# Kernel tuning notes

Hardware: AMD Instinct MI355X
Metric: run time of the kernel (lower is better)

The kernel has to match this reference:

```python
"""Hybrid bidirectional encoder trunk (Hymba-style parallel head groups).

Each layer applies a pre-RMSNorm mixing sub-layer and then a pre-RMSNorm channel sub-layer. In the mixing sub-layer, ONE combined input projection is split into:
  * 4 head groups of a chunked gMLP spatial-gating unit: u * (W_s v + b), with a full 128x128 position-mixing matrix per group inside each 128-token chunk;
  * 4 heads of multi-head latent attention: low-rank q / kv latents and a shared decoupled rotary key, over all positions in both directions.
The group outputs are RMS-normalised, concatenated and passed through ONE output projection. The channel sub-layer is a dense squared-ReLU MLP. The trunk ends with a final RMSNorm.

Inputs:  x_prompt (BATCH, SEQ, D_MODEL), x_sample (DEC_BATCH, DEC_SEQ, D_MODEL), plus weights stacked over DEPTH.
Outputs: (y_prompt (BATCH, SEQ, D_MODEL), y_sample (DEC_BATCH, DEC_SEQ, D_MODEL)).
"""
import jax, jax.numpy as jnp
from jax import lax

D_MODEL = 1024
BATCH = 8
SEQ = 4096
DEPTH = 1
DEC_BATCH = 32
DEC_SEQ = 2048

MIX_WIDTH = D_MODEL
A_WIDTH = MIX_WIDTH // 2
A_HEADS = 4
A_HEAD_DIM = A_WIDTH // A_HEADS
CHUNK = 128
B_HEADS = 4
NOPE_DIM = 128
ROPE_DIM = 64
V_DIM = 128
QK_DIM = NOPE_DIM + ROPE_DIM
B_WIDTH = B_HEADS * V_DIM
Q_RANK = 384
KV_RANK = 256
IN_COLS = 2 * A_WIDTH + Q_RANK + KV_RANK + ROPE_DIM
D_FF = 4 * D_MODEL
Q_BLOCK = 128
ROPE_BASE = 10000.0
EPS = 1e-6
ATTN_SCALE = QK_DIM ** -0.5


def rms_norm(x, g):
    xf = x.astype(jnp.float32)
    y = xf * lax.rsqrt(jnp.mean(xf * xf, axis=-1, keepdims=True) + EPS)
    return (y * g.astype(jnp.float32)).astype(x.dtype)


def rope_tables(seq):
    inv = 1.0 / (ROPE_BASE ** (jnp.arange(0, ROPE_DIM, 2, dtype=jnp.float32) / ROPE_DIM))
    ang = jnp.arange(seq, dtype=jnp.float32)[:, None] * inv[None, :]
    return jnp.cos(ang), jnp.sin(ang)


def apply_rope(x, cos, sin):
    x1, x2 = jnp.split(x.astype(jnp.float32), 2, axis=-1)
    c = cos[None, :, None, :]
    s = sin[None, :, None, :]
    return jnp.concatenate([x1 * c - x2 * s, x1 * s + x2 * c], axis=-1).astype(x.dtype)


def chunked_spatial_gating(u, v, sgu_norm, w_spatial, b_spatial):
    bsz, seq, _ = u.shape
    n_chunks = seq // CHUNK
    v = rms_norm(v.reshape(bsz, seq, A_HEADS, A_HEAD_DIM), sgu_norm.reshape(A_HEADS, A_HEAD_DIM))
    v = v.reshape(bsz, n_chunks, CHUNK, A_HEADS, A_HEAD_DIM)
    s = jnp.einsum('hpq,bcqhd->bcphd', w_spatial, v) + b_spatial.T[None, None, :, :, None]
    return u * s.reshape(bsz, seq, A_WIDTH)


def latent_attention(c_q, c_kv, k_rope, q_norm, w_uq, kv_norm, w_ukv, cos, sin):
    bsz, seq, _ = c_q.shape
    q = jnp.einsum('bsr,rn->bsn', rms_norm(c_q, q_norm), w_uq).reshape(bsz, seq, B_HEADS, QK_DIM)
    kv = jnp.einsum('bsr,rn->bsn', rms_norm(c_kv, kv_norm), w_ukv).reshape(bsz, seq, B_HEADS, NOPE_DIM + V_DIM)
    q_nope, q_pe = q[..., :NOPE_DIM], q[..., NOPE_DIM:]
    k_nope, v = kv[..., :NOPE_DIM], kv[..., NOPE_DIM:]
    q_pe = apply_rope(q_pe, cos, sin)
    k_pe = apply_rope(k_rope[:, :, None, :], cos, sin)
    q = jnp.concatenate([q_nope, q_pe], axis=-1) * ATTN_SCALE
    k = jnp.concatenate([k_nope, jnp.broadcast_to(k_pe, (bsz, seq, B_HEADS, ROPE_DIM))], axis=-1)
    q_blocks = q.reshape(bsz, seq // Q_BLOCK, Q_BLOCK, B_HEADS, QK_DIM).transpose(1, 0, 2, 3, 4)

    def attend(qb):
        sc = jnp.einsum('bqhd,bkhd->bhqk', qb, k).astype(jnp.float32)
        p = jax.nn.softmax(sc, axis=-1).astype(v.dtype)
        return jnp.einsum('bhqk,bkhd->bqhd', p, v)

    o = lax.map(attend, q_blocks)
    return o.transpose(1, 0, 2, 3, 4).reshape(bsz, seq, B_WIDTH)


def encoder_layer(x, norm_mix, w_in, sgu_norm, w_spatial, b_spatial, q_norm, w_uq, kv_norm, w_ukv,
                  out_norm_a, out_norm_b, w_out, norm_ffn, w_ff1, w_ff2, cos, sin):
    h = rms_norm(x, norm_mix)
    z = jnp.einsum('bsd,dn->bsn', h, w_in)
    uv = jax.nn.gelu(z[..., :2 * A_WIDTH])
    u, v = uv[..., :A_WIDTH], uv[..., A_WIDTH:]
    o = 2 * A_WIDTH
    c_q = z[..., o:o + Q_RANK]
    o = o + Q_RANK
    c_kv = z[..., o:o + KV_RANK]
    o = o + KV_RANK
    k_rope = z[..., o:o + ROPE_DIM]
    y_a = chunked_spatial_gating(u, v, sgu_norm, w_spatial, b_spatial)
    y_b = latent_attention(c_q, c_kv, k_rope, q_norm, w_uq, kv_norm, w_ukv, cos, sin)
    y = jnp.concatenate([rms_norm(y_a, out_norm_a), rms_norm(y_b, out_norm_b)], axis=-1)
    x = x + jnp.einsum('bsm,md->bsd', y, w_out)
    h = rms_norm(x, norm_ffn)
    f = jnp.square(jax.nn.relu(jnp.einsum('bsd,df->bsf', h, w_ff1)))
    return x + jnp.einsum('bsf,fd->bsd', f, w_ff2)


def run_trunk(x, norm_mix, w_in, sgu_norm, w_spatial, b_spatial, q_norm, w_uq, kv_norm, w_ukv,
              out_norm_a, out_norm_b, w_out, norm_ffn, w_ff1, w_ff2, norm_final):
    cos, sin = rope_tables(x.shape[1])
    for l in range(DEPTH):
        x = encoder_layer(x, norm_mix[l], w_in[l], sgu_norm[l], w_spatial[l], b_spatial[l],
                          q_norm[l], w_uq[l], kv_norm[l], w_ukv[l], out_norm_a[l], out_norm_b[l],
                          w_out[l], norm_ffn[l], w_ff1[l], w_ff2[l], cos, sin)
    return rms_norm(x, norm_final)


def setup_inputs(seed: int = 0) -> dict:
    key = jax.random.key(seed)
    ks = jax.random.split(key, 20)
    f32 = jnp.float32

    def nrm(k, shape, scale):
        return jax.random.normal(k, shape, dtype=f32) * scale

    def gain(k, shape):
        return 1.0 + 0.02 * jax.random.normal(k, shape, dtype=f32)

    L = DEPTH
    return {
        "x_prompt": jax.random.normal(ks[0], (BATCH, SEQ, D_MODEL), dtype=f32),
        "x_sample": jax.random.normal(ks[1], (DEC_BATCH, DEC_SEQ, D_MODEL), dtype=f32),
        "norm_mix": gain(ks[2], (L, D_MODEL)),
        "w_in": nrm(ks[3], (L, D_MODEL, IN_COLS), D_MODEL ** -0.5),
        "sgu_norm": gain(ks[4], (L, A_WIDTH)),
        "w_spatial": nrm(ks[5], (L, A_HEADS, CHUNK, CHUNK), CHUNK ** -0.5),
        "b_spatial": 1.0 + 0.1 * jax.random.normal(ks[6], (L, A_HEADS, CHUNK), dtype=f32),
        "q_norm": gain(ks[7], (L, Q_RANK)),
        "w_uq": nrm(ks[8], (L, Q_RANK, B_HEADS * QK_DIM), Q_RANK ** -0.5),
        "kv_norm": gain(ks[9], (L, KV_RANK)),
        "w_ukv": nrm(ks[10], (L, KV_RANK, B_HEADS * (NOPE_DIM + V_DIM)), KV_RANK ** -0.5),
        "out_norm_a": gain(ks[11], (L, A_WIDTH)),
        "out_norm_b": gain(ks[12], (L, B_WIDTH)),
        "w_out": nrm(ks[13], (L, MIX_WIDTH, D_MODEL), MIX_WIDTH ** -0.5),
        "norm_ffn": gain(ks[14], (L, D_MODEL)),
        "w_ff1": nrm(ks[15], (L, D_MODEL, D_FF), D_MODEL ** -0.5),
        "w_ff2": nrm(ks[16], (L, D_FF, D_MODEL), D_FF ** -0.5),
        "norm_final": gain(ks[17], (D_MODEL,)),
    }


def reference(x_prompt, x_sample, norm_mix, w_in, sgu_norm, w_spatial, b_spatial, q_norm, w_uq,
              kv_norm, w_ukv, out_norm_a, out_norm_b, w_out, norm_ffn, w_ff1, w_ff2, norm_final):
    y_prompt = run_trunk(x_prompt, norm_mix, w_in, sgu_norm, w_spatial, b_spatial, q_norm, w_uq,
                         kv_norm, w_ukv, out_norm_a, out_norm_b, w_out, norm_ffn, w_ff1, w_ff2, norm_final)
    y_sample = run_trunk(x_sample, norm_mix, w_in, sgu_norm, w_spatial, b_spatial, q_norm, w_uq,
                         kv_norm, w_ukv, out_norm_a, out_norm_b, w_out, norm_ffn, w_ff1, w_ff2, norm_final)
    return (y_prompt, y_sample)
```

## Files before the change

kernel.hip:

```cpp
#include <hip/hip_runtime.h>
#include <hip/hip_cooperative_groups.h>
#include <cstdio>
#include <cstdint>
namespace pg8 {
#define PG8_LAS __attribute__((address_space(3)))
typedef unsigned short bf16_t;
typedef short bf16x8 __attribute__((ext_vector_type(8)));
typedef float f32x4 __attribute__((ext_vector_type(4)));
typedef unsigned u32x4 __attribute__((ext_vector_type(4)));
constexpr int BM = 256, BK = 64, HALF = 128, HTB = HALF * BK * 2  , STAGE_BYTES = 8 * HTB, NXCD = 8, WGM = 8;

__host__ __device__ __forceinline__ int lds_byte(int r, int c) { const int st = (r >> 4) * 2 + (c >> 5), rr = r & 15, cc = c & 31, ob = rr * 64 + cc * 2; return st * 1024 + (ob ^ (((ob >> 9) & 1) << 5)); }
__host__ __device__ __forceinline__ void stage_rc(int b, int& R, int& C) { const int st = b / 1024, sb = b % 1024, swz = sb ^ (((sb >> 9) & 1) << 5); R = (st >> 1) * 16 + swz / 64; C = (st & 1) * 32 + (swz % 64) / 2; }
__host__ __device__ __forceinline__ int perm32(int rho) { const int n = rho >> 4, i = rho & 15; return 8 * (i >> 2) + 4 * n + (i & 3); }

struct Unit { int pm, pn; };
struct Gemm { const bf16_t* A; const bf16_t* Bt; int M, N, K, lda, ldb; };

struct StaticOrder {
    int nM, nN, nwg, G, c;
    __host__ __device__ void init(int M, int N, int G_, int c_) { nM = M / BM; nN = N / BM; nwg = nM * nN; G = G_; c = c_; }
    __host__ __device__ bool next(int i, Unit& u) const {
        const long L = (long)i * G + c; if (L >= nwg) return false;
        int wgid = (int)L; { const int q = nwg / NXCD, r = nwg % NXCD, xcd = wgid % NXCD, off = wgid / NXCD; wgid = (xcd < r ? xcd * (q + 1) : r * (q + 1) + (xcd - r) * q) + off; }
// ... 234 lines not shown
            PG8_WAIT_V(6); PG8_BAR; PG8_MMA(1, 1, At, B1); PG8_BAR;
            }
        }
        if constexpr (ALIGN_EPI) { if (wr == 0) PG8_BAR; }
        if constexpr (!Epi::AFTER_DRAIN) { E(acc, cur, wr, wc, fr, fq); S.done(cur); }
        if (!has_next) break;
#pragma unroll
        for (int a = 0; a < 2; ++a)
#pragma unroll
            for (int b = 0; b < 2; ++b)
#pragma unroll
                for (int m = 0; m < 4; ++m)
#pragma unroll
                    for (int n = 0; n < 2; ++n) acc[a][b][m][n] = (f32x4){0.f, 0.f, 0.f, 0.f};
        cur = nxt; cA = nA; cB = nB; ++ui;
        if constexpr (ALIGN_EPI) { if (wr == 1) PG8_BAR; }
    }
    PG8_WAIT_V(0);
    if constexpr (!ALIGN_EPI) { if (wr == 0) PG8_BAR; }
    PG8_BAR;
    if constexpr (Epi::AFTER_DRAIN) { E.fused(acc, cur, wr, wc, fr, fq, lds, wid, lane); S.done(cur); }
#undef PG8_SA
#undef PG8_SB
#undef PG8_STAGE
#undef PG8_LDA
#undef PG8_LDB
#undef PG8_MMA
#undef PG8_WAIT_V
#undef PG8_WAIT_L
#undef PG8_BAR
#undef PG8_SCHED
}
}

namespace att {
using bf16x8 = __attribute__((ext_vector_type(8))) short;
using s16x4  = __attribute__((ext_vector_type(4))) short;
using f32x16 = __attribute__((ext_vector_type(16))) float;
using u32x4  = __attribute__((ext_vector_type(4))) unsigned;
typedef unsigned short bf16_t;
constexpr int DQK = 192, DV = 128, NW = 8, QBLK = 32, KVBLK = 64;
constexpr int LDQ = 768, LDK = 768, LDV = 512, LDY = 1024;
constexpr float THR = 11.5f;
constexpr int KROW = 400;
constexpr int SHM_V = KVBLK * DV * 2, SHM_K = KVBLK * KROW;
constexpr int SHM_ATTN = 2 * SHM_V + 2 * SHM_K + NW * 96 * 4;
#define KSWZ(row, colB) ((row) * KROW + (colB))
#define SBAR() __builtin_amdgcn_sched_barrier(0)
__device__ __forceinline__ int crow(int r, int hi) { return (r & 3) + 8 * (r >> 2) + 4 * hi; }
__device__ __forceinline__ unsigned cvtpk(float lo, float hi) { unsigned r; asm volatile("v_cvt_pk_bf16_f32 %0, %1, %2" : "=v"(r) : "v"(lo), "v"(hi)); return r; }

__device__ __forceinline__ void partialSM(f32x16& p0, f32x16& p1, float& m_reg, float& mn, float& alpha) {
  float pmax = p0[0];
#pragma unroll
  for (int r = 1; r < 16; ++r) pmax = fmaxf(pmax, p0[r]);
#pragma unroll
  for (int r = 0; r < 16; ++r) pmax = fmaxf(pmax, p1[r]);
  { auto rr = __builtin_amdgcn_permlane32_swap(__float_as_uint(pmax), __float_as_uint(pmax), false, false);
    pmax = fmaxf(__uint_as_float(rr[0]), __uint_as_float(rr[1])); }
  if (__builtin_expect(__all(pmax - m_reg <= THR), 1)) { mn = m_reg; alpha = 1.f; }
  else { mn = fmaxf(m_reg, pmax); alpha = __builtin_amdgcn_exp2f(m_reg - mn); m_reg = mn; }
#pragma unroll
  for (int r = 0; r < 16; ++r) p0[r] = p0[r] - mn;
#pragma unroll
  for (int r = 0; r < 16; ++r) p1[r] = p1[r] - mn;
#pragma unroll
  for (int r = 0; r < 16; ++r) p0[r] = __builtin_amdgcn_exp2f(p0[r]);
}
__device__ __forceinline__ void finishSM(f32x16& p0, f32x16& p1, float alpha, float& l_reg, bf16x8& pa0, bf16x8& pa1, bf16x8& pa2, bf16x8& pa3) {
#pragma unroll
  for (int r = 0; r < 16; ++r) p1[r] = __builtin_amdgcn_exp2f(p1[r]);
  float ps = 0;
#pragma unroll
  for (int r = 0; r < 16; ++r) ps += p0[r];
#pragma unroll
  for (int r = 0; r < 16; ++r) ps += p1[r];
  { auto rr = __builtin_amdgcn_permlane32_swap(__float_as_uint(ps), __float_as_uint(ps), false, false);
    ps = __uint_as_float(rr[0]) + __uint_as_float(rr[1]); }
  l_reg = l_reg * alpha + ps;
#define PK4(P, BASE, OUT) do { unsigned a0 = cvtpk(P[BASE + 0], P[BASE + 1]), a1 = cvtpk(P[BASE + 2], P[BASE + 3]);   \
    unsigned b0 = cvtpk(P[BASE + 4], P[BASE + 5]), b1 = cvtpk(P[BASE + 6], P[BASE + 7]);                              \
    auto r0 = __builtin_amdgcn_permlane32_swap(a0, b0, false, false); auto r1 = __builtin_amdgcn_permlane32_swap(a1, b1, false, false); \
    u32x4 w = {r0[0], r1[0], r0[1], r1[1]}; OUT = *reinterpret_cast<bf16x8*>(&w); } while (0)
  PK4(p0, 0, pa0); PK4(p0, 8, pa1); PK4(p1, 0, pa2); PK4(p1, 8, pa3);
#undef PK4
}
__device__ __forceinline__ void qkt(f32x16& p0, f32x16& p1, const char* Ks, const bf16x8* qr, int r32, int hi) {
  p0 = f32x16{}; p1 = f32x16{};
  const char* kb = Ks + r32 * KROW + hi * 16;
#pragma unroll
  for (int d0 = 0; d0 < 12; ++d0) {
    bf16x8 b0 = *reinterpret_cast<const bf16x8*>(kb + d0 * 32);
    bf16x8 b1 = *reinterpret_cast<const bf16x8*>(kb + 32 * KROW + d0 * 32);
    p0 = __builtin_amdgcn_mfma_f32_32x32x16_bf16(b0, qr[d0], p0, 0, 0, 0);
    p1 = __builtin_amdgcn_mfma_f32_32x32x16_bf16(b1, qr[d0], p1, 0, 0, 0); }
}
__device__ __forceinline__ int v_st(int k, int c) { const int kk = (k & ~0xC) | ((k & 4) << 1) | ((k & 8) >> 1); return ((kk >> 3) * 4 + (c >> 5)) * 512 + ((kk & 7) * 32 + (c & 31)) * 2; }
__device__ __forceinline__ int v_rd_base(int lane) { return ((lane & 3) << 3) | (((lane >> 2) & 3) << 6) | (((lane >> 4) & 1) << 5) | (((lane >> 5) & 1) << 8); }
constexpr int v_rd_off(int d0, int ks, int half) { return d0 * 512 + ks * 4096 + half * 2048; }
template <int OFF> __device__ __forceinline__ s16x4 tr_read(int vb) {
  s16x4 r; asm volatile("ds_read_b64_tr_b16 %0, %1 offset:%2" : "=&v"(r) : "v"(vb), "i"(OFF) : "memory"); return r;
}
#define PKV(L, H) (bf16x8){L[0], L[1], L[2], L[3], H[0], H[1], H[2], H[3]}
template <int D0> __device__ __forceinline__ void pv_one(f32x16& od, int vb, bf16x8 pa0, bf16x8 pa1, bf16x8 pa2, bf16x8 pa3) {
  const s16x4 l0 = tr_read<v_rd_off(D0, 0, 0)>(vb), h0 = tr_read<v_rd_off(D0, 0, 1)>(vb), l1 = tr_read<v_rd_off(D0, 1, 0)>(vb), h1 = tr_read<v_rd_off(D0, 1, 1)>(vb);
  const s16x4 l2 = tr_read<v_rd_off(D0, 2, 0)>(vb), h2 = tr_read<v_rd_off(D0, 2, 1)>(vb), l3 = tr_read<v_rd_off(D0, 3, 0)>(vb), h3 = tr_read<v_rd_off(D0, 3, 1)>(vb);
  asm volatile("s_waitcnt lgkmcnt(0)" ::: "memory"); SBAR();
  od = __builtin_amdgcn_mfma_f32_32x32x16_bf16(pa0, PKV(l0, h0), od, 0, 0, 0);
  od = __builtin_amdgcn_mfma_f32_32x32x16_bf16(pa1, PKV(l1, h1), od, 0, 0, 0);
  od = __builtin_amdgcn_mfma_f32_32x32x16_bf16(pa2, PKV(l2, h2), od, 0, 0, 0);
  od = __builtin_amdgcn_mfma_f32_32x32x16_bf16(pa3, PKV(l3, h3), od, 0, 0, 0);
}
__device__ __forceinline__ void pv_d0(f32x16* o, int vb, bf16x8 pa0, bf16x8 pa1, bf16x8 pa2, bf16x8 pa3) {
  pv_one<0>(o[0], vb, pa0, pa1, pa2, pa3); pv_one<1>(o[1], vb, pa0, pa1, pa2, pa3); pv_one<2>(o[2], vb, pa0, pa1, pa2, pa3); pv_one<3>(o[3], vb, pa0, pa1, pa2, pa3);
}

__device__ __forceinline__ void attn_head(const bf16_t* __restrict__ Qb, const bf16_t* __restrict__ Kh, const bf16_t* __restrict__ Vh, bf16_t* Yb, int seq, char* lds) {
  int tid_ = threadIdx.x; asm volatile("" : "+v"(tid_));
  const int tid = tid_, wid = __builtin_amdgcn_readfirstlane(tid >> 6), lane = tid & 63, r32 = lane & 31, hi = lane >> 5;
  char* V_lds = lds; char* K_lds = lds + 2 * SHM_V;
  float* ws = (float*)(lds + 2 * SHM_V + 2 * SHM_K) + wid * 96; float* li_l = ws; float* al_l = ws + 32;
  float m_reg = -1e30f, l_reg = 0; f32x16 o[4] = {}; bf16x8 qr[12];
  const bf16_t* Qw = Qb + (long)(wid * QBLK + r32) * LDQ + hi * 8;
#pragma unroll
  for (int d0 = 0; d0 < 12; ++d0) qr[d0] = *reinterpret_cast<const bf16x8*>(Qw + d0 * 16);
  const int sr = tid >> 4, sc = (tid & 15) * 8, vst0 = v_st(sr, sc), vst1 = v_st(32 + sr, sc);
  int kgo[3], klo[3];
#pragma unroll
  for (int i = 0; i < 3; ++i) { const int idx = tid + 512 * i, row = idx / 24, g = idx % 24; kgo[i] = row * LDK + g * 8; klo[i] = KSWZ(row, g * 16); }
  const int vb0 = (int)(uintptr_t)V_lds + v_rd_base(lane);
  struct { bf16x8 vs0, vs1, ks0, ks1, ks2; } sr_[1];
#define SLOAD(i, k0) do { sr_[i].vs0 = *reinterpret_cast<const bf16x8*>(&Vh[(long)((k0) + sr) * LDV + sc]); sr_[i].vs1 = *reinterpret_cast<const bf16x8*>(&Vh[(long)((k0) + 32 + sr) * LDV + sc]); \
    sr_[i].ks0 = *reinterpret_cast<const bf16x8*>(&Kh[(long)(k0) * LDK + kgo[0]]); sr_[i].ks1 = *reinterpret_cast<const bf16x8*>(&Kh[(long)(k0) * LDK + kgo[1]]); \
    sr_[i].ks2 = *reinterpret_cast<const bf16x8*>(&Kh[(long)(k0) * LDK + kgo[2]]); } while (0)
#define SWRITE(b, i) do { *(bf16x8*)(V_lds + (b) * SHM_V + vst0) = sr_[i].vs0; *(bf16x8*)(V_lds + (b) * SHM_V + vst1) = sr_[i].vs1; \
    *(bf16x8*)(K_lds + (b) * SHM_K + klo[0]) = sr_[i].ks0; *(bf16x8*)(K_lds + (b) * SHM_K + klo[1]) = sr_[i].ks1; *(bf16x8*)(K_lds + (b) * SHM_K + klo[2]) = sr_[i].ks2; } while (0)
#define SWAIT() asm volatile("s_waitcnt vmcnt(0)" ::: "memory")
#define RESC(a) do { if (__any((a) < 1.f)) { if (hi == 0) al_l[r32] = (a); asm volatile("s_waitcnt lgkmcnt(0)" ::: "memory"); \
    _Pragma("unroll") for (int d = 0; d < 4; ++d) _Pragma("unroll") for (int r = 0; r < 16; ++r) o[d][r] *= al_l[crow(r, hi)]; } } while (0)
  f32x16 pA0, pA1, pB0, pB1; float mnA, mnB, alA, alB; bf16x8 pa0, pa1, pa2, pa3; const int NT = seq / KVBLK;
  constexpr int SE = 0, SO = 0;
  SLOAD(SE, 0); asm volatile("s_waitcnt vmcnt(0)" ::: "memory"); SWRITE(0, SE); __syncthreads();
  qkt(pA0, pA1, K_lds, qr, r32, hi); partialSM(pA0, pA1, m_reg, mnA, alA);
  SLOAD(SO, KVBLK);
  SWAIT(); SWRITE(1, SO); __syncthreads();
  for (int j = 1; j + 1 < NT; j += 2) {
    SBAR(); qkt(pB0, pB1, K_lds + SHM_K, qr, r32, hi);
    finishSM(pA0, pA1, alA, l_reg, pa0, pa1, pa2, pa3); SBAR();
    SLOAD(SE, (j + 1) * KVBLK); SBAR();
    pv_d0(o, vb0, pa0, pa1, pa2, pa3); partialSM(pB0, pB1, m_reg, mnB, alB);
    __syncthreads(); SWAIT(); SWRITE(0, SE);
    RESC(alB); __syncthreads();
    SBAR(); qkt(pA0, pA1, K_lds, qr, r32, hi);
    finishSM(pB0, pB1, alB, l_reg, pa0, pa1, pa2, pa3); SBAR();
    SLOAD(SO, (j + 2) * KVBLK); SBAR();
    pv_d0(o, vb0 + SHM_V, pa0, pa1, pa2, pa3); partialSM(pA0, pA1, m_reg, mnA, alA);
    __syncthreads(); SWAIT(); SWRITE(1, SO);
    RESC(alA); __syncthreads();
  }
  SBAR(); qkt(pB0, pB1, K_lds + SHM_K, qr, r32, hi);
  finishSM(pA0, pA1, alA, l_reg, pa0, pa1, pa2, pa3); SBAR();
  pv_d0(o, vb0, pa0, pa1, pa2, pa3); partialSM(pB0, pB1, m_reg, mnB, alB);
  __syncthreads(); RESC(alB);
  finishSM(pB0, pB1, alB, l_reg, pa0, pa1, pa2, pa3); SBAR();
  pv_d0(o, vb0 + SHM_V, pa0, pa1, pa2, pa3);
  if (hi == 0) li_l[r32] = l_reg; asm volatile("s_waitcnt lgkmcnt(0)" ::: "memory");
  bf16_t* stg = (bf16_t*)(lds + SHM_ATTN) + wid * 4096;
#pragma unroll
  for (int r = 0; r < 16; ++r) { const int orow = crow(r, hi); const float rl = __builtin_amdgcn_rcpf(li_l[orow]);
#pragma unroll
    for (int d0 = 0; d0 < 4; ++d0) stg[orow * 128 + d0 * 32 + r32] = (bf16_t)(cvtpk(o[d0][r] * rl, 0.f) & 0xffffu); }
  asm volatile("s_waitcnt lgkmcnt(0)" ::: "memory");
  int le = threadIdx.x & 63; asm volatile("" : "+v"(le));
  bf16_t* Yw = Yb + (long)(wid * QBLK + (le >> 4)) * LDY + (le & 15) * 8; float* sq_l = ws + 64;
#pragma unroll
  for (int i = 0; i < 8; ++i) { const u32x4 v = *(const u32x4*)(stg + (i * 4 + (le >> 4)) * 128 + (le & 15) * 8); float s = 0.f;
#pragma unroll
    for (int e = 0; e < 4; ++e) { const float a = __uint_as_float(v[e] << 16), b = __uint_as_float(v[e] & 0xffff0000u); s += a * a + b * b; }
    s += __shfl_xor(s, 1); s += __shfl_xor(s, 2); s += __shfl_xor(s, 4); s += __shfl_xor(s, 8);
    if ((le & 15) == 0) sq_l[i * 4 + (le >> 4)] += s;
    *(u32x4*)(Yw + (long)(i * 4) * LDY) = v; }
  __syncthreads();
#undef SLOAD
#undef SWRITE
#undef SWAIT
#undef RESC
}
__device__ __forceinline__ void attn_unit(const bf16_t* Q, const bf16_t* KF, const bf16_t* VF, bf16_t* Y, const float* gb, int rowbase, int q0, int seq, char* lds) {
  int tid_ = threadIdx.x; asm volatile("" : "+v"(tid_));
  const int tid = tid_, wid = __builtin_amdgcn_readfirstlane(tid >> 6); int lane = tid & 63;
  float* sq_l = (float*)(lds + 2 * SHM_V + 2 * SHM_K) + wid * 96 + 64;
  if (lane < 32) sq_l[lane] = 0.f;
#pragma unroll 1
  for (int h = 0; h < 4; ++h)
    attn_head(Q + (long)(rowbase + q0) * LDQ + h * DQK, KF + (long)rowbase * LDK + h * DQK, VF + (long)rowbase * LDV + h * DV, Y + (long)(rowbase + q0) * LDY + 512 + h * DV, seq, lds);
  asm volatile("" : "+v"(lane));
  float ssq[8];
#pragma unroll
  for (int i = 0; i < 8; ++i) ssq[i] = __builtin_amdgcn_rsqf(sq_l[i * 4 + (lane >> 4)] * (1.0f / 512.0f) + 1e-6f);
  bf16_t* Yw = Y + (long)(rowbase + q0 + wid * QBLK + (lane >> 4)) * LDY + 512 + (lane & 15) * 8;
#pragma unroll 1
  for (int h = 0; h < 4; ++h) { const float* gp = gb + h * 128 + (lane & 15) * 8; const pg8::f32x4 g0 = *(const pg8::f32x4*)gp, g1 = *(const pg8::f32x4*)(gp + 4);
#pragma unroll
    for (int i = 0; i < 8; ++i) { bf16_t* p = Yw + (long)(i * 4) * LDY + h * 128; const u32x4 v = *(const u32x4*)p; const float rs = ssq[i]; u32x4 w;
      w.x = cvtpk(__uint_as_float(v.x << 16) * rs * g0[0], __uint_as_float(v.x & 0xffff0000u) * rs * g0[1]); w.y = cvtpk(__uint_as_float(v.y << 16) * rs * g0[2], __uint_as_float(v.y & 0xffff0000u) * rs * g0[3]);
      w.z = cvtpk(__uint_as_float(v.z << 16) * rs * g1[0], __uint_as_float(v.z & 0xffff0000u) * rs * g1[1]); w.w = cvtpk(__uint_as_float(v.w << 16) * rs * g1[2], __uint_as_float(v.w & 0xffff0000u) * rs * g1[3]);
      *(u32x4*)p = w; } }
}
#undef KSWZ
#undef SBAR
#undef PKV
}

namespace sgu {
using att::bf16x8; using att::s16x4; using att::f32x16; using att::bf16_t;
typedef unsigned u32x2 __attribute__((ext_vector_type(2)));
__device__ __forceinline__ float bf2f(unsigned short b) { return __uint_as_float((unsigned)b << 16); }
#define SG_PK(L, H) (bf16x8){L[0], L[1], L[2], L[3], H[0], H[1], H[2], H[3]}
template <int KS, int J> __device__ __forceinline__ bf16x8 vfrag(int vbh) {
  const s16x4 l = att::tr_read<(KS >> 2) * 16384 + J * 512 + (KS & 3) * 4096>(vbh), h = att::tr_read<(KS >> 2) * 16384 + J * 512 + (KS & 3) * 4096 + 2048>(vbh);
  asm volatile("s_waitcnt lgkmcnt(0)" ::: "memory"); return SG_PK(l, h);
}
__device__ __forceinline__ void sgu_unit(const bf16_t* __restrict__ Z, const bf16_t* __restrict__ Ws, const float* __restrict__ bsp, const float* __restrict__ gsgu, const float* __restrict__ ga,
                                         bf16_t* __restrict__ Y, int chunk, char* lds) {
  int tid_ = threadIdx.x; asm volatile("" : "+v"(tid_));
  const int tid = tid_, wid = __builtin_amdgcn_readfirstlane(tid >> 6), lane = tid & 63, r32 = lane & 31, hi = lane >> 5;
  const long row0 = (long)chunk * 128;
#pragma unroll 1
  for (int it = 0; it < 4; ++it) {
    bf16x8 raw[4];
#pragma unroll
    for (int i = 0; i < 4; ++i) { const int idx = tid + 512 * (it * 4 + i), row = idx >> 6, g = idx & 63; raw[i] = *reinterpret_cast<const bf16x8*>(Z + (row0 + row) * 1792 + 512 + g * 8); }
#pragma unroll
    for (int i = 0; i < 4; ++i) { const int idx = tid + 512 * (it * 4 + i), row = idx >> 6, g = idx & 63;
      float f[8]; float ss = 0.f;
#pragma unroll
      for (int e = 0; e < 8; ++e) { f[e] = bf2f((unsigned short)raw[i][e]); ss += f[e] * f[e]; }
      ss += __shfl_xor(ss, 1); ss += __shfl_xor(ss, 2); ss += __shfl_xor(ss, 4); ss += __shfl_xor(ss, 8);
      const float rs = __builtin_amdgcn_rsqf(ss * (1.0f / 128.0f) + 1e-6f);
      const pg8::f32x4 g0 = *(const pg8::f32x4*)(gsgu + g * 8), g1 = *(const pg8::f32x4*)(gsgu + g * 8 + 4);
      pg8::f32x4 a = {f[0] * rs * g0[0], f[1] * rs * g0[1], f[2] * rs * g0[2], f[3] * rs * g0[3]}, b = {f[4] * rs * g1[0], f[5] * rs * g1[1], f[6] * rs * g1[2], f[7] * rs * g1[3]};
      const pg8::u32x4 w = pg8::pack8(a, b);
      *(pg8::u32x4*)(lds + ((g >> 4) * 2 + (row >> 6)) * 16384 + att::v_st(row & 63, (g & 15) * 8)) = w; }
  }
  __syncthreads();
  const int pb = wid >> 1, dsel = wid & 1;
  const int vb = (int)(uintptr_t)lds + att::v_rd_base(lane) + dsel * 1024;
  const long row = row0 + 32 * pb + r32;
  float yreg[4][2][16]; float ssq = 0.f;
#pragma unroll
  for (int h = 0; h < 4; ++h) {
    f32x16 acc0 = {}, acc1 = {};
    const bf16_t* wp = Ws + (long)(h * 128 + 32 * pb + r32) * 128 + 8 * hi;
    const int vbh = vb + h * 32768;
#define SG_STEP(KS) do { const bf16x8 wf = *reinterpret_cast<const bf16x8*>(wp + 16 * KS); const bf16x8 v0 = vfrag<KS, 0>(vbh), v1 = vfrag<KS, 1>(vbh); \
      acc0 = __builtin_amdgcn_mfma_f32_32x32x16_bf16(v0, wf, acc0, 0, 0, 0); acc1 = __builtin_amdgcn_mfma_f32_32x32x16_bf16(v1, wf, acc1, 0, 0, 0); } while (0)
    SG_STEP(0); SG_STEP(1); SG_STEP(2); SG_STEP(3); SG_STEP(4); SG_STEP(5); SG_STEP(6); SG_STEP(7);
#undef SG_STEP
    const float bb = bsp[h * 128 + 32 * pb + r32];
#pragma unroll
    for (int j = 0; j < 2; ++j)
#pragma unroll
      for (int rq = 0; rq < 4; ++rq) { const int d = 32 * (2 * dsel + j) + 8 * rq + 4 * hi;
        const u32x2 uu = *reinterpret_cast<const u32x2*>(Z + row * 1792 + h * 128 + d);
        const float u0 = __uint_as_float(uu.x << 16), u1 = __uint_as_float(uu.x & 0xffff0000u), u2 = __uint_as_float(uu.y << 16), u3 = __uint_as_float(uu.y & 0xffff0000u);
        const f32x16& ac = j ? acc1 : acc0;
        const float y0 = (ac[4 * rq + 0] + bb) * u0, y1 = (ac[4 * rq + 1] + bb) * u1, y2 = (ac[4 * rq + 2] + bb) * u2, y3 = (ac[4 * rq + 3] + bb) * u3;
        yreg[h][j][4 * rq + 0] = y0; yreg[h][j][4 * rq + 1] = y1; yreg[h][j][4 * rq + 2] = y2; yreg[h][j][4 * rq + 3] = y3;
        ssq += (y0 * y0 + y1 * y1) + (y2 * y2 + y3 * y3); }
  }
  ssq += __shfl_xor(ssq, 32);
  float* xs = (float*)(lds + 131072);
  if (hi == 0) xs[wid * 32 + r32] = ssq;
  __syncthreads();
  const float tot = xs[wid * 32 + r32] + xs[(wid ^ 1) * 32 + r32];
  const float rs = __builtin_amdgcn_rsqf(tot * (1.0f / 512.0f) + 1e-6f);
#pragma unroll
  for (int h = 0; h < 4; ++h)
#pragma unroll
    for (int j = 0; j < 2; ++j)
#pragma unroll
      for (int rq = 0; rq < 4; ++rq) { const int c = h * 128 + 32 * (2 * dsel + j) + 8 * rq + 4 * hi; const pg8::f32x4 gg = *(const pg8::f32x4*)(ga + c);
        u32x2 w; w.x = pg8::cvt_pk_bf16(yreg[h][j][4 * rq + 0] * rs * gg[0], yreg[h][j][4 * rq + 1] * rs * gg[1]); w.y = pg8::cvt_pk_bf16(yreg[h][j][4 * rq + 2] * rs * gg[2], yreg[h][j][4 * rq + 3] * rs * gg[3]);
        *reinterpret_cast<u32x2*>(Y + row * 1024 + c) = w; }
  __syncthreads();
}
#undef SG_PK
}

typedef unsigned short bf16;
typedef float f32x4 __attribute__((ext_vector_type(4)));
typedef unsigned v4u __attribute__((ext_vector_type(4)));
#define LAS __attribute__((address_space(3)))
constexpr int M_P = 8 * 4096, M_S = 32 * 2048, M = M_P + M_S;
constexpr int DM = 1024, NZ = 1792, FF = 4096;
constexpr size_t MiB = 1u << 20;
constexpr size_t WS_WIN = 1 * MiB, WS_WUQ = 5 * MiB, WS_WUKV = 6 * MiB, WS_WOUT = 7 * MiB, WS_W1 = 9 * MiB, WS_W2 = 17 * MiB, WS_WS = 25 * MiB, WS_ROPEC = 26 * MiB, WS_ROPES = 27 * MiB;
constexpr size_t WS_ST1 = 28 * MiB, WS_ST2 = 36 * MiB;
constexpr size_t WS_XN = 48 * MiB;
constexpr size_t WS_Z = 240 * MiB, WS_KF = 576 * MiB, WS_VF = 720 * MiB, WS_Y = 816 * MiB;
constexpr size_t WS_F = 240 * MiB, WS_END = 1008 * MiB;
constexpr int LDS_BYTES = att::SHM_ATTN + 65536 > 131072 + 4096 ? att::SHM_ATTN + 65536 : 131072 + 4096;
constexpr int NWAVES = 8;

__device__ __forceinline__ unsigned f2bf(float f) { unsigned u = __builtin_bit_cast(unsigned, f); return (u + 0x7fffu + ((u >> 16) & 1u)) >> 16; }
__device__ __forceinline__ unsigned pk2(float lo, float hi) { return f2bf(lo) | (f2bf(hi) << 16); }
__device__ __forceinline__ float wave_sum(float v) {
#pragma unroll
    for (int o = 1; o < 64; o <<= 1) v += __shfl_xor(v, o);
    return v;
}
__device__ __forceinline__ int colmap(int mode, int nd) {
    if (mode == 1) { if (nd < 1664) return nd; if (nd < 1728) { const int j = nd - 1664; return 1664 + (j & 1) * 32 + (j >> 1); } return -1; }
    if (mode == 2) { const int h = nd / 192, d = nd % 192; if (d < 128) return nd; const int j = d - 128; return h * 192 + 128 + (j & 1) * 32 + (j >> 1); }
    if (mode == 3) { const int t = nd >> 9, hh = (nd >> 7) & 3, d = nd & 127; return hh * 256 + t * 128 + d; }
    return nd;
}
__device__ __forceinline__ void transpose_item(const float* W, int K, int N, int Npad, bf16* WT, const float* gain, int mode, LAS float* scr, int item, int lane) {
    const int nblk = Npad / 32, kb = item / nblk, nb = item % nblk, k0 = 64 * kb, n0 = 32 * nb;
    const int src = colmap(mode, n0 + (lane & 31));
#pragma unroll 8
    for (int i = 0; i < 32; ++i) { const int kk = 2 * i + (lane >> 5); float v = 0.f; if (src >= 0) { v = W[(size_t)(k0 + kk) * N + src]; if (gain) v *= gain[k0 + kk]; } scr[kk * 33 + (lane & 31)] = v; }
    asm volatile("s_waitcnt lgkmcnt(0)" ::: "memory");
    const int c = lane & 7;
#pragma unroll
    for (int j = 0; j < 4; ++j) { const int n = (lane >> 3) + 8 * j; const LAS float* s = scr + (8 * c) * 33 + n;
        v4u o; o.x = pk2(s[0 * 33], s[1 * 33]); o.y = pk2(s[2 * 33], s[3 * 33]); o.z = pk2(s[4 * 33], s[5 * 33]); o.w = pk2(s[6 * 33], s[7 * 33]);
        *(v4u*)(WT + (size_t)(n0 + n) * K + k0 + 8 * c) = o; }
    asm volatile("s_waitcnt lgkmcnt(0)" ::: "memory");
}
struct Params { const float* in[18]; float* out; unsigned char* ws; int ph_lo, ph_hi; };
enum { I_XP = 0, I_XS, I_NMIX, I_WIN, I_SGUN, I_WSP, I_BSP, I_QN, I_WUQ, I_KVN, I_WUKV, I_ONA, I_ONB, I_WOUT, I_NFFN, I_W1, I_W2, I_NFIN };

__global__ void __launch_bounds__(NWAVES * 64, 2) mega_fwd(Params p) {
    extern __shared__ __attribute__((aligned(16))) unsigned char lds[];
    namespace cg = cooperative_groups;
    const int tid = threadIdx.x, lane = tid & 63, wave = __builtin_amdgcn_readfirstlane(tid >> 6);
    const int G = gridDim.x, bx = blockIdx.x;
    const int vcu = (G % 8 == 0) ? (bx % 8) * (G / 8) + bx / 8 : bx;
    unsigned char* ws = p.ws;
    bf16* Win_t = (bf16*)(ws + WS_WIN); bf16* Wuq_t = (bf16*)(ws + WS_WUQ); bf16* Wukv_t = (bf16*)(ws + WS_WUKV); bf16* Wout_t = (bf16*)(ws + WS_WOUT);
    bf16* W1_t = (bf16*)(ws + WS_W1); bf16* W2_t = (bf16*)(ws + WS_W2); bf16* Wsb = (bf16*)(ws + WS_WS);
    float* ropec = (float*)(ws + WS_ROPEC); float* ropes = (float*)(ws + WS_ROPES); float* stat1 = (float*)(ws + WS_ST1); float* stat2 = (float*)(ws + WS_ST2);
    bf16* XN = (bf16*)(ws + WS_XN); bf16* Qb = XN; bf16* XB = XN;
    bf16* Z = (bf16*)(ws + WS_Z); bf16* KF = (bf16*)(ws + WS_KF); bf16* VF = (bf16*)(ws + WS_VF); bf16* Y = (bf16*)(ws + WS_Y); bf16* Fb = (bf16*)(ws + WS_F);
    const int lo = p.ph_lo, hi_ = p.ph_hi;
#ifndef PHMASK
#define PHMASK 0xFF
#endif
#define IN(k) ((((PHMASK) >> (k)) & 1) && lo <= (k) && (k) < hi_)
#define SEAM(k) do { if (IN(k) && IN((k) + 1)) { __threadfence(); cg::this_grid().sync(); } } while (0)
    const int gw = vcu * NWAVES + wave, NGW = G * NWAVES;

    if (IN(0)) {
        LAS float* scr = (LAS float*)((LAS unsigned char*)lds + wave * 16384);
        constexpr int I_A = 16 * 56, I_B = 6 * 24, I_C = 4 * 32, I_D = 16 * 32, I_E = 16 * 128, I_F = 64 * 32;
        for (int it = gw; it < I_A + I_B + I_C + I_D + I_E + I_F; it += NGW) {
            int r = it;
            if (r < I_A) { transpose_item(p.in[I_WIN], 1024, 1728, 1792, Win_t, p.in[I_NMIX], 1, scr, r, lane); continue; } r -= I_A;
            if (r < I_B) { transpose_item(p.in[I_WUQ], 384, 768, 768, Wuq_t, p.in[I_QN], 2, scr, r, lane); continue; } r -= I_B;
            if (r < I_C) { transpose_item(p.in[I_WUKV], 256, 1024, 1024, Wukv_t, p.in[I_KVN], 3, scr, r, lane); continue; } r -= I_C;
            if (r < I_D) { transpose_item(p.in[I_WOUT], 1024, 1024, 1024, Wout_t, nullptr, 0, scr, r, lane); continue; } r -= I_D;
            if (r < I_E) { transpose_item(p.in[I_W1], 1024, 4096, 4096, W1_t, p.in[I_NFFN], 0, scr, r, lane); continue; } r -= I_E;
            transpose_item(p.in[I_W2], 4096, 1024, 1024, W2_t, nullptr, 0, scr, r, lane);
        }
        for (int i = bx * 512 + tid; i < 4 * 128 * 128 / 2; i += G * 512) { const float a = p.in[I_WSP][2 * i], b = p.in[I_WSP][2 * i + 1]; ((unsigned*)Wsb)[i] = pk2(a, b); }
        for (int i = bx * 512 + tid; i < 4096 * 32; i += G * 512) { const int pos = i >> 5, k = i & 31;
            const float inv = __builtin_amdgcn_exp2f(-(float)k * 0.41524101186092029f); const float ang = (float)pos * inv;
            const double t = (double)ang * 0.15915494309189535; const float fr = (float)(t - __builtin_floor(t));
            ropec[i] = __builtin_amdgcn_cosf(fr); ropes[i] = __builtin_amdgcn_sinf(fr); }
        for (int m = gw; m < M; m += NGW) {
            const float* xrow = (m < M_P) ? p.in[I_XP] + (size_t)m * DM : p.in[I_XS] + (size_t)(m - M_P) * DM;
            const f32x4* xr = (const f32x4*)xrow + lane; f32x4 v[4]; float s = 0.f;
#pragma unroll
            for (int j = 0; j < 4; ++j) { v[j] = xr[64 * j]; s += (v[j].x * v[j].x + v[j].y * v[j].y) + (v[j].z * v[j].z + v[j].w * v[j].w); }
            const float rstd = __builtin_amdgcn_rsqf(wave_sum(s) * (1.f / DM) + 1e-6f);
            unsigned long long* o8 = (unsigned long long*)(XN + (size_t)m * DM) + lane;
#pragma unroll
            for (int j = 0; j < 4; ++j) o8[64 * j] = (unsigned long long)pk2(v[j].x * rstd, v[j].y * rstd) | ((unsigned long long)pk2(v[j].z * rstd, v[j].w * rstd) << 32);
        }
    }
    SEAM(0);
    if (IN(1)) {
        pg8::Gemm g{XN, Win_t, M, NZ, DM, DM, DM}; pg8::StaticOrder S; S.init(M, NZ, G, bx);
        pg8::EpiZ E{Z, KF, stat1, ropec, ropes};
        pg8::gemm_phase<pg8::EpiZ, pg8::StaticOrder, true, true>((LAS unsigned char*)lds, g, S, E);
    }
    SEAM(1);
    if (IN(2)) {
#ifndef NO_GQ
        { pg8::Gemm g{Z + 1024, Wuq_t, M, 768, 384, NZ, 384}; pg8::StaticOrder S; S.init(M, 768, G, bx);
          pg8::EpiQ E{Qb, stat1, ropec, ropes};
          pg8::gemm_phase<pg8::EpiQ, pg8::StaticOrder, true, true>((LAS unsigned char*)lds, g, S, E); }
#endif
#ifndef NO_GKV
        { pg8::Gemm g{Z + 1408, Wukv_t, M, 1024, 256, NZ, 256}; pg8::StaticOrder S; S.init(M, 1024, G, bx);
          pg8::EpiKV E{KF, VF, stat1};
          pg8::gemm_phase<pg8::EpiKV, pg8::StaticOrder, true, true>((LAS unsigned char*)lds, g, S, E); }
#endif
        __syncthreads();
#ifndef NO_SGU
        for (int c = vcu; c < M / 128; c += G) sgu::sgu_unit(Z, Wsb, p.in[I_BSP], p.in[I_SGUN], p.in[I_ONA], Y, c, (char*)lds);
#endif
    }
    SEAM(2);
    if (IN(3)) {
        for (int it = 0;; ++it) {
            int u;
            if (G == 256) { if (vcu < 128) { if (it > 0) break; u = vcu; } else { if (it > 1) break; u = 128 + 2 * (vcu - 128) + it; } }
            else { u = bx + it * G; if (u >= 384) break; }
            const int s_ = u - 128;
            const int rowbase = (u < 128) ? (u >> 4) * 4096 : M_P + (s_ >> 3) * 2048, q0 = (u < 128) ? (u & 15) * 256 : (s_ & 7) * 256, seq = (u < 128) ? 4096 : 2048;
            att::attn_unit(Qb, KF, VF, Y, p.in[I_ONB], rowbase, q0, seq, (char*)lds);
        }
    }
    SEAM(3);
    if (IN(4)) {
        pg8::Gemm g{Y, Wout_t, M, DM, DM, DM, DM}; pg8::StaticOrder S; S.init(M, DM, G, bx);
        pg8::EpiX1 E{p.in[I_XP], p.in[I_XS], p.out, XB, stat2};
        pg8::gemm_phase<pg8::EpiX1, pg8::StaticOrder, true, true>((LAS unsigned char*)lds, g, S, E);
    }
    SEAM(4);
    if (IN(5)) {
        pg8::Gemm g{XB, W1_t, M, FF, DM, DM, DM}; pg8::StaticOrder S; S.init(M, FF, G, bx);
        pg8::EpiF E{Fb, stat2};
        pg8::gemm_phase<pg8::EpiF, pg8::StaticOrder, true, true>((LAS unsigned char*)lds, g, S, E);
    }
    SEAM(5);
    if (IN(6)) {
        pg8::Gemm g{Fb, W2_t, M, DM, FF, FF, FF}; pg8::StaticOrder S; S.init(M, DM, G, bx);
        pg8::EpiX2 E{p.out};
        pg8::gemm_phase<pg8::EpiX2, pg8::StaticOrder, true, true>((LAS unsigned char*)lds, g, S, E);
    }
    SEAM(6);
    if (IN(7)) {
        const f32x4* gf = (const f32x4*)p.in[I_NFIN] + lane;
        for (int m = gw; m < M; m += NGW) {
            f32x4* xr = (f32x4*)(p.out + (size_t)m * DM) + lane; f32x4 v[4]; float s = 0.f;
#pragma unroll
            for (int j = 0; j < 4; ++j) { v[j] = xr[64 * j]; s += (v[j].x * v[j].x + v[j].y * v[j].y) + (v[j].z * v[j].z + v[j].w * v[j].w); }
            const float rstd = __builtin_amdgcn_rsqf(wave_sum(s) * (1.f / DM) + 1e-6f);
#pragma unroll
            for (int j = 0; j < 4; ++j) xr[64 * j] = v[j] * rstd * gf[64 * j];
        }
    }
#undef IN
#undef SEAM
}

#ifndef MK_N_LAUNCHES
#define MK_N_LAUNCHES 1
#endif
extern "C" void kernel_launch(void* const* d_in, const int* in_sizes, int n_in, void* d_out, int out_size, void* d_ws, size_t ws_size, hipStream_t stream) {
    static int grid = 0;
    if (grid == 0) {
        if (n_in != 18 || in_sizes[0] != M_P * DM || in_sizes[1] != M_S * DM || out_size != M * DM || ws_size < WS_END) {
            fprintf(stderr, "kernel_launch: unexpected shapes (n_in %d, in0 %d, in1 %d, out %d, ws %zu); nothing launched\n", n_in, n_in > 0 ? in_sizes[0] : -1, n_in > 1 ? in_sizes[1] : -1, out_size, ws_size); grid = -1; return; }
        int dev = 0, cus = 0, per_cu = 0;
        if (hipGetDevice(&dev) != hipSuccess || hipDeviceGetAttribute(&cus, hipDeviceAttributeMultiprocessorCount, dev) != hipSuccess) { grid = -1; return; }
        if (hipFuncSetAttribute((const void*)mega_fwd, hipFuncAttributeMaxDynamicSharedMemorySize, LDS_BYTES) != hipSuccess) { fprintf(stderr, "kernel_launch: hipFuncSetAttribute failed\n"); grid = -1; return; }
        if (hipOccupancyMaxActiveBlocksPerMultiprocessor(&per_cu, (const void*)mega_fwd, NWAVES * 64, LDS_BYTES) != hipSuccess || per_cu < 1) { fprintf(stderr, "kernel_launch: occupancy query says %d\n", per_cu); per_cu = 1; }
        (void)hipGetLastError();
        grid = cus * per_cu;
    }
    if (grid < 0) return;
    Params a{};
    for (int i = 0; i < 18; ++i) a.in[i] = (const float*)d_in[i];
    a.out = (float*)d_out; a.ws = (unsigned char*)d_ws;
    if (MK_N_LAUNCHES == 1) {
        a.ph_lo = 0; a.ph_hi = 8;
        void* args[] = {&a};
        const hipError_t e = hipLaunchCooperativeKernel((const void*)mega_fwd, dim3(grid), dim3(NWAVES * 64), args, LDS_BYTES, stream);
        if (e != hipSuccess) fprintf(stderr, "kernel_launch: cooperative launch failed: %s (grid %d)\n", hipGetErrorString(e), grid);
    } else {
        for (int ph = 0; ph < 8; ++ph) { a.ph_lo = ph; a.ph_hi = ph + 1; hipLaunchKernelGGL(mega_fwd, dim3(grid), dim3(NWAVES * 64), LDS_BYTES, stream, a); }
    }
}
```

Before: 4.163 ms.

## Replace cooperative grid sync with hierarchical per-XCD atomic barrier

Swaps the cooperative-groups grid sync at most phase seams for a custom two-level barrier. Blocks first count arrivals within their XCD, then one leader per XCD joins a top-level generation counter. The aim is to cut grid-wide synchronisation latency by keeping most atomic traffic inside an XCD. It adds a memset of the barrier region before each launch, extra LDS for control words, and spin timeouts whose correctness depends on all blocks being co-resident.

```diff
diff --git a/kernel.hip b/kernel.hip
--- a/kernel.hip
+++ b/kernel.hip
@@ -560,6 +560,8 @@
 constexpr size_t WS_F = 240 * MiB, WS_END = 1008 * MiB;
 constexpr int LDS_BYTES = att::SHM_ATTN + 65536 > 131072 + 4096 ? att::SHM_ATTN + 65536 : 131072 + 4096;
 constexpr int NWAVES = 8;
+constexpr int LDS_CTL_OFF = LDS_BYTES, LDS_TOTAL = LDS_BYTES + 64;
+constexpr size_t WS_BAR = 0, BAR_ZERO_BYTES = 16384;
 
 __device__ __forceinline__ unsigned f2bf(float f) { unsigned u = __builtin_bit_cast(unsigned, f); return (u + 0x7fffu + ((u >> 16) & 1u)) >> 16; }
 __device__ __forceinline__ unsigned pk2(float lo, float hi) { return f2bf(lo) | (f2bf(hi) << 16); }
@@ -587,6 +589,75 @@
         *(v4u*)(WT + (size_t)(n0 + n) * K + k0 + 8 * c) = o; }
     asm volatile("s_waitcnt lgkmcnt(0)" ::: "memory");
 }
+typedef __attribute__((address_space(1))) unsigned gu32;
+#define XB_TMO      128
+#define XB_XCNT(j)  (256  + 64 * (j))
+#define XB_XSUB(j)  (1280 + 64 * (j))
+#define XB_XGEN(j)  (2304 + 64 * (j))
+#define XB_TOP      3328
+#define XB_TOPGEN   3392
+#define XCD_BAR_WORDS 3456
+#define XB_SPIN_CAP (1u << 18)
+
+__device__ __forceinline__ unsigned xb_ld(unsigned* p)              { return __hip_atomic_load(p, __ATOMIC_RELAXED, __HIP_MEMORY_SCOPE_AGENT); }
+__device__ __forceinline__ unsigned xb_add(unsigned* p, unsigned v) { return __hip_atomic_fetch_add(p, v, __ATOMIC_RELAXED, __HIP_MEMORY_SCOPE_AGENT); }
+__device__ __forceinline__ unsigned xb_xcc_id() { return (unsigned)__builtin_amdgcn_s_getreg((3 << 11) | 20) & 0xFu; }
+#define XB_SPIN(cond, bar) do { unsigned _sp = 0; while (cond) { __builtin_amdgcn_s_sleep(1); \
+    if ((++_sp & 255u) == 0u) { if (xb_ld(&(bar)[XB_TMO])) break; if (_sp > XB_SPIN_CAP) { atomicAdd(&(bar)[XB_TMO], 1u); break; } } } } while (0)
+
+struct XcdBarrier {
+    unsigned* bar; unsigned x;
+    volatile LAS unsigned* st;
+};
+
+__device__ __forceinline__ XcdBarrier xcd_barrier_post(unsigned* bar, volatile LAS unsigned* st) {
+    XcdBarrier b; b.bar = bar; b.x = xb_xcc_id(); b.st = st;
+    if (threadIdx.x == 0) (void)xb_add(&bar[XB_XCNT(b.x)], 1u);
+    return b;
+}
+__device__ __forceinline__ void xcd_barrier_complete(unsigned* bar, unsigned x, unsigned& nloc, unsigned& nx) {
+    const unsigned G = gridDim.x * gridDim.y * gridDim.z;
+    unsigned sum, cnt, mine, sp = 0u;
+    for (;;) {
+        sum = 0u; cnt = 0u; mine = 0u;
+#pragma unroll
+        for (unsigned j = 0; j < 16; ++j) { const unsigned c = xb_ld(&bar[XB_XCNT(j)]); sum += c; cnt += (c > 0u) ? 1u : 0u; mine = (j == x) ? c : mine; }
+        if (sum == G) break;
+        __builtin_amdgcn_s_sleep(1);
+        if ((++sp & 255u) == 0u) { if (xb_ld(&bar[XB_TMO])) break; if (sp > XB_SPIN_CAP) { atomicAdd(&bar[XB_TMO], 1u); break; } }
+    }
+    nloc = mine > 0u ? mine : 1u; nx = cnt > 0u ? cnt : 1u;
+}
+
+__device__ __forceinline__ void xcd_barrier(const XcdBarrier& b) {
+    asm volatile("s_waitcnt vmcnt(0)" ::: "memory");
+    __syncthreads();
+    if (threadIdx.x == 0) {
+        unsigned* bar = b.bar;
+        __builtin_amdgcn_s_waitcnt(0);
+        unsigned nloc = b.st[0], nx = b.st[1];
+        if (nloc == 0u) { xcd_barrier_complete(bar, b.x, nloc, nx); b.st[0] = nloc; b.st[1] = nx; }
+        const unsigned old = xb_add(&bar[XB_XSUB(b.x)], 1u);
+        const unsigned gen = old / nloc;
+        if (old + 1u == (gen + 1u) * nloc) {
+            __builtin_amdgcn_fence(__ATOMIC_RELEASE, "agent");
+            asm volatile("s_waitcnt vmcnt(0)" ::: "memory");
+            const unsigned og = xb_add(&bar[XB_TOP], 1u);
+            const unsigned tg = og / nx;
+            if (og + 1u == (tg + 1u) * nx) xb_add(&bar[XB_TOPGEN], 1u);
+            else XB_SPIN(xb_ld(&bar[XB_TOPGEN]) == tg, bar);
+            __builtin_amdgcn_fence(__ATOMIC_ACQUIRE, "agent");
+            xb_add(&bar[XB_XGEN(b.x)], 1u);
+            asm volatile("s_waitcnt vmcnt(0)" ::: "memory");
+        } else {
+            XB_SPIN(xb_ld(&bar[XB_XGEN(b.x)]) == gen, bar);
+            __builtin_amdgcn_fence(__ATOMIC_ACQUIRE, "agent");
+            asm volatile("s_waitcnt vmcnt(0)" ::: "memory");
+        }
+    }
+    __syncthreads();
+}
+
 struct Params { const float* in[18]; float* out; unsigned char* ws; int ph_lo, ph_hi; };
 enum { I_XP = 0, I_XS, I_NMIX, I_WIN, I_SGUN, I_WSP, I_BSP, I_QN, I_WUQ, I_KVN, I_WUKV, I_ONA, I_ONB, I_WOUT, I_NFFN, I_W1, I_W2, I_NFIN };
 
@@ -603,11 +674,16 @@
     bf16* XN = (bf16*)(ws + WS_XN); bf16* Qb = XN; bf16* XB = XN;
     bf16* Z = (bf16*)(ws + WS_Z); bf16* KF = (bf16*)(ws + WS_KF); bf16* VF = (bf16*)(ws + WS_VF); bf16* Y = (bf16*)(ws + WS_Y); bf16* Fb = (bf16*)(ws + WS_F);
     const int lo = p.ph_lo, hi_ = p.ph_hi;
+    volatile LAS unsigned* bst = (volatile LAS unsigned*)((LAS unsigned char*)lds + LDS_CTL_OFF);
+    if (tid < 16) bst[tid] = 0u;
+    __syncthreads();
+    XcdBarrier bar; bar.bar = (unsigned*)(ws + WS_BAR); bar.x = 0; bar.st = bst;
+    if (hi_ - lo > 1) bar = xcd_barrier_post((unsigned*)(ws + WS_BAR), bst);
 #ifndef PHMASK
 #define PHMASK 0xFF
 #endif
 #define IN(k) ((((PHMASK) >> (k)) & 1) && lo <= (k) && (k) < hi_)
-#define SEAM(k) do { if (IN(k) && IN((k) + 1)) { __threadfence(); cg::this_grid().sync(); } } while (0)
+#define SEAM(k) do { if (IN(k) && IN((k) + 1)) { if ((k) == 0) cg::this_grid().sync(); else xcd_barrier(bar); } } while (0)
     const int gw = vcu * NWAVES + wave, NGW = G * NWAVES;
 
     if (IN(0)) {
@@ -716,21 +792,22 @@
             fprintf(stderr, "kernel_launch: unexpected shapes (n_in %d, in0 %d, in1 %d, out %d, ws %zu); nothing launched\n", n_in, n_in > 0 ? in_sizes[0] : -1, n_in > 1 ? in_sizes[1] : -1, out_size, ws_size); grid = -1; return; }
         int dev = 0, cus = 0, per_cu = 0;
         if (hipGetDevice(&dev) != hipSuccess || hipDeviceGetAttribute(&cus, hipDeviceAttributeMultiprocessorCount, dev) != hipSuccess) { grid = -1; return; }
-        if (hipFuncSetAttribute((const void*)mega_fwd, hipFuncAttributeMaxDynamicSharedMemorySize, LDS_BYTES) != hipSuccess) { fprintf(stderr, "kernel_launch: hipFuncSetAttribute failed\n"); grid = -1; return; }
-        if (hipOccupancyMaxActiveBlocksPerMultiprocessor(&per_cu, (const void*)mega_fwd, NWAVES * 64, LDS_BYTES) != hipSuccess || per_cu < 1) { fprintf(stderr, "kernel_launch: occupancy query says %d\n", per_cu); per_cu = 1; }
+        if (hipFuncSetAttribute((const void*)mega_fwd, hipFuncAttributeMaxDynamicSharedMemorySize, LDS_TOTAL) != hipSuccess) { fprintf(stderr, "kernel_launch: hipFuncSetAttribute failed\n"); grid = -1; return; }
+        if (hipOccupancyMaxActiveBlocksPerMultiprocessor(&per_cu, (const void*)mega_fwd, NWAVES * 64, LDS_TOTAL) != hipSuccess || per_cu < 1) { fprintf(stderr, "kernel_launch: occupancy query says %d\n", per_cu); per_cu = 1; }
         (void)hipGetLastError();
         grid = cus * per_cu;
     }
     if (grid < 0) return;
+    if (hipMemsetAsync((char*)d_ws + WS_BAR, 0, BAR_ZERO_BYTES, stream) != hipSuccess) { fprintf(stderr, "kernel_launch: memset failed\n"); return; }
     Params a{};
     for (int i = 0; i < 18; ++i) a.in[i] = (const float*)d_in[i];
     a.out = (float*)d_out; a.ws = (unsigned char*)d_ws;
     if (MK_N_LAUNCHES == 1) {
         a.ph_lo = 0; a.ph_hi = 8;
         void* args[] = {&a};
-        const hipError_t e = hipLaunchCooperativeKernel((const void*)mega_fwd, dim3(grid), dim3(NWAVES * 64), args, LDS_BYTES, stream);
+        const hipError_t e = hipLaunchCooperativeKernel((const void*)mega_fwd, dim3(grid), dim3(NWAVES * 64), args, LDS_TOTAL, stream);
         if (e != hipSuccess) fprintf(stderr, "kernel_launch: cooperative launch failed: %s (grid %d)\n", hipGetErrorString(e), grid);
     } else {
-        for (int ph = 0; ph < 8; ++ph) { a.ph_lo = ph; a.ph_hi = ph + 1; hipLaunchKernelGGL(mega_fwd, dim3(grid), dim3(NWAVES * 64), LDS_BYTES, stream, a); }
-    }
-}
+        for (int ph = 0; ph < 8; ++ph) { a.ph_lo = ph; a.ph_hi = ph + 1; hipLaunchKernelGGL(mega_fwd, dim3(grid), dim3(NWAVES * 64), LDS_TOTAL, stream, a); }
+    }
+}
```

Result: faster. 3.693 ms (-11.3%).
